# Kernel optimization log

Hardware: AMD Instinct MI355X
Metric: run time of the kernel (lower is better)

## Reference

```python
"""Hybrid bidirectional encoder layer (parallel gated branches), applied to two request batches with the same weights.

Inputs:  x_prompt (BATCH, SEQ, D_MODEL), x_sample (DEC_BATCH, DEC_SEQ, D_MODEL), plus weights.
Outputs: (y_prompt (BATCH, SEQ, D_MODEL), y_sample (DEC_BATCH, DEC_SEQ, D_MODEL)).

Per layer:
  h = RMSNorm(x); z = h @ W_in  (one combined projection, columns split into
      [sgu_u | sgu_v | q | k | v | gate_A | gate_B])
  branch A: chunked spatial gating unit  u * (W_s[g] v_chunk + b[g])  (full 128x128 per group, bidirectional)
  branch B: banded windowed GQA (|i-j| <= 128) with QK-norm, T5 relative bias, per-head sink logit
  x = x + (sigmoid(gate_A) * A + sigmoid(gate_B) * B) @ W_o
  x = x + relu(RMSNorm(x) @ W1)^2 @ W2
"""
import math
import jax, jax.numpy as jnp
from jax import lax

D_MODEL = 1024
BATCH = 8
SEQ = 4096
DEPTH = 1
DEC_BATCH = 8
DEC_SEQ = 8192

CHUNK = 128
SGU_WIDTH = D_MODEL
SGU_GROUPS = 8
SGU_GROUP_DIM = SGU_WIDTH // SGU_GROUPS
N_HEADS = 8
N_KV_HEADS = 2
HEAD_DIM = D_MODEL // N_HEADS
Q_PER_KV = N_HEADS // N_KV_HEADS
WINDOW = 128
BLOCK = 128
N_BUCKETS = 32
MAX_DISTANCE = 128
D_FF = 4 * D_MODEL
EPS = 1e-6
NEG_INF = -1e30
SPLITS = [SGU_WIDTH,
          2 * SGU_WIDTH,
          2 * SGU_WIDTH + N_HEADS * HEAD_DIM,
          2 * SGU_WIDTH + (N_HEADS + N_KV_HEADS) * HEAD_DIM,
          2 * SGU_WIDTH + (N_HEADS + 2 * N_KV_HEADS) * HEAD_DIM,
          2 * SGU_WIDTH + (N_HEADS + 2 * N_KV_HEADS) * HEAD_DIM + D_MODEL]
IN_COLS = SPLITS[-1] + D_MODEL


def rms_norm(x, g):
    xf = x.astype(jnp.float32)
    y = xf * lax.rsqrt(jnp.mean(xf * xf, axis=-1, keepdims=True) + EPS)
    return (y * g.astype(jnp.float32)).astype(x.dtype)


def t5_bucket(rel):
    nb = N_BUCKETS // 2
    max_exact = nb // 2
    ret = jnp.where(rel > 0, nb, 0)
    n = jnp.abs(rel)
    nf = jnp.maximum(n, 1).astype(jnp.float32)
    large = max_exact + (jnp.log(nf / max_exact) / math.log(MAX_DISTANCE / max_exact)
                         * (nb - max_exact)).astype(jnp.int32)
    large = jnp.minimum(large, nb - 1)
    return ret + jnp.where(n < max_exact, n, large)


def sgu_mixer(u, v, g_norm, w_s, b_s):
    B, S, _ = u.shape
    u = jax.nn.gelu(u)
    v = rms_norm(jax.nn.gelu(v), g_norm)
    vc = v.reshape(B, S // CHUNK, CHUNK, SGU_GROUPS, SGU_GROUP_DIM)
    mixed = jnp.einsum('gpq,bnqgc->bnpgc', w_s, vc) + b_s.T[None, None, :, :, None]
    return u * mixed.reshape(B, S, SGU_WIDTH)


def band_blocks(t):
    B, S, K, D = t.shape
    nblk = S // BLOCK
    tp = jnp.pad(t, ((0, 0), (BLOCK, BLOCK), (0, 0), (0, 0))).reshape(B, nblk + 2, BLOCK, K, D)
    return jnp.concatenate([tp[:, :-2], tp[:, 1:-1], tp[:, 2:]], axis=2)


def window_attention(q, k, v, q_g, k_g, sink, rel_bias):
    B, S, _ = q.shape
    nblk = S // BLOCK
    q = rms_norm(q.reshape(B, S, N_HEADS, HEAD_DIM), q_g)
    k = rms_norm(k.reshape(B, S, N_KV_HEADS, HEAD_DIM), k_g)
    v = v.reshape(B, S, N_KV_HEADS, HEAD_DIM)
    qb = q.reshape(B, nblk, BLOCK, N_KV_HEADS, Q_PER_KV, HEAD_DIM)
    kb = band_blocks(k)
    vb = band_blocks(v)
    s = jnp.einsum('bnpkgd,bnrkd->bnkgpr', qb, kb).astype(jnp.float32) * (HEAD_DIM ** -0.5)
    p_idx = jnp.arange(BLOCK, dtype=jnp.int32)[:, None]
    r_idx = jnp.arange(3 * BLOCK, dtype=jnp.int32)[None, :]
    rel = r_idx - BLOCK - p_idx
    bias = rel_bias.astype(jnp.float32)[t5_bucket(rel)]
    bias = jnp.transpose(bias, (2, 0, 1)).reshape(N_KV_HEADS, Q_PER_KV, BLOCK, 3 * BLOCK)
    in_window = jnp.abs(rel) <= WINDOW
    key_pos = (jnp.arange(nblk, dtype=jnp.int32)[:, None] - 1) * BLOCK + r_idx
    in_range = (key_pos >= 0) & (key_pos < S)
    mask = in_window[None, :, :] & in_range[:, None, :]
    s = jnp.where(mask[None, :, None, None, :, :], s + bias[None, None], NEG_INF)
    sink_l = sink.astype(jnp.float32).reshape(N_KV_HEADS, Q_PER_KV)[None, None, :, :, None, None]
    m = jnp.maximum(jnp.max(s, axis=-1, keepdims=True), sink_l)
    e = jnp.exp(s - m)
    probs = e / (jnp.sum(e, axis=-1, keepdims=True) + jnp.exp(sink_l - m))
    o = jnp.einsum('bnkgpr,bnrkd->bnpkgd', probs.astype(vb.dtype), vb)
    return o.reshape(B, S, N_HEADS * HEAD_DIM)


def encoder_layer(x, rel_bias, norm1_g, w_in, sgu_g, w_s, b_s, q_g, k_g, sink, w_o,
                  norm2_g, w_ff1, w_ff2):
    h = rms_norm(x, norm1_g)
    z = h @ w_in
    u, v, q, k, vv, ga, gb = jnp.split(z, SPLITS, axis=-1)
    ya = sgu_mixer(u, v, sgu_g, w_s, b_s)
    yb = window_attention(q, k, vv, q_g, k_g, sink, rel_bias)
    merged = jax.nn.sigmoid(ga) * ya + jax.nn.sigmoid(gb) * yb
    x = x + merged @ w_o
    h2 = rms_norm(x, norm2_g)
    return x + jnp.square(jax.nn.relu(h2 @ w_ff1)) @ w_ff2


def setup_inputs(seed: int = 0) -> dict:
    key = jax.random.key(seed)
    ks = jax.random.split(key, 16)
    f32 = jnp.float32
    nrm = lambda k, shape, s: jax.random.normal(k, shape, f32) * s
    return {
        "x_prompt": nrm(ks[0], (BATCH, SEQ, D_MODEL), 1.0),
        "x_sample": nrm(ks[1], (DEC_BATCH, DEC_SEQ, D_MODEL), 1.0),
        "rel_bias": nrm(ks[2], (N_BUCKETS, N_HEADS), 0.5),
        "norm1_g": 1.0 + nrm(ks[3], (DEPTH, D_MODEL), 0.02),
        "w_in": nrm(ks[4], (DEPTH, D_MODEL, IN_COLS), D_MODEL ** -0.5),
        "sgu_norm_g": 1.0 + nrm(ks[5], (DEPTH, SGU_WIDTH), 0.02),
        "w_spatial": nrm(ks[6], (DEPTH, SGU_GROUPS, CHUNK, CHUNK), CHUNK ** -0.5),
        "b_spatial": 1.0 + nrm(ks[7], (DEPTH, SGU_GROUPS, CHUNK), 0.02),
        "q_norm_g": 1.0 + nrm(ks[8], (DEPTH, HEAD_DIM), 0.02),
        "k_norm_g": 1.0 + nrm(ks[9], (DEPTH, HEAD_DIM), 0.02),
        "sink_logit": nrm(ks[10], (DEPTH, N_HEADS), 0.5),
        "w_o": nrm(ks[11], (DEPTH, D_MODEL, D_MODEL), D_MODEL ** -0.5),
        "norm2_g": 1.0 + nrm(ks[12], (DEPTH, D_MODEL), 0.02),
        "w_ff1": nrm(ks[13], (DEPTH, D_MODEL, D_FF), D_MODEL ** -0.5),
        "w_ff2": nrm(ks[14], (DEPTH, D_FF, D_MODEL), D_FF ** -0.5),
    }


def reference(x_prompt, x_sample, rel_bias, norm1_g, w_in, sgu_norm_g, w_spatial, b_spatial,
              q_norm_g, k_norm_g, sink_logit, w_o, norm2_g, w_ff1, w_ff2):
    def trunk(x):
        for l in range(DEPTH):
            x = encoder_layer(x, rel_bias, norm1_g[l], w_in[l], sgu_norm_g[l], w_spatial[l],
                              b_spatial[l], q_norm_g[l], k_norm_g[l], sink_logit[l], w_o[l],
                              norm2_g[l], w_ff1[l], w_ff2[l])
        return x
    y_prompt = trunk(x_prompt)
    y_sample = trunk(x_sample)
    return (y_prompt, y_sample)
```

## Files before the change

### kernel.hip

```cpp
#include <hip/hip_runtime.h>
#include <hip/hip_cooperative_groups.h>
#include <cstdio>
namespace cg = cooperative_groups;

#define LAS __attribute__((address_space(3)))
typedef unsigned short bf16_t;
typedef short bf16x8 __attribute__((ext_vector_type(8)));
typedef float f32x4 __attribute__((ext_vector_type(4)));
typedef float f32x16 __attribute__((ext_vector_type(16)));
typedef unsigned u32x4 __attribute__((ext_vector_type(4)));
typedef unsigned u32x2 __attribute__((ext_vector_type(2)));

#ifndef N_LAUNCHES
#define N_LAUNCHES 1
#endif

constexpr int MP = 8 * 4096, MS = 8 * 8192, MTOK = MP + MS;
constexpr int DM = 1024, NIN = 5632, DFF = 4096;
constexpr float EPS = 1e-6f;
constexpr float LOG2E = 1.4426950408889634f;
constexpr size_t MiB = 1u << 20;
constexpr size_t WS_WT = 0, WS_WOT = 12 * MiB, WS_W1T = 14 * MiB, WS_W2T = 22 * MiB;
constexpr size_t WS_Q = 32 * MiB;
constexpr size_t WS_U = 224 * MiB;
constexpr size_t WS_SA = 416 * MiB, WS_SB = 608 * MiB;
constexpr size_t WS_K = 800 * MiB;
constexpr size_t WS_VT = 848 * MiB;
constexpr size_t WS_HID = 224 * MiB;
constexpr size_t WS_PART = 992 * MiB;
constexpr size_t WS_END = 1000 * MiB;
constexpr size_t DO_H = 0, DO_GVT = 192 * MiB;

constexpr int KT_PITCH = 272, VT_PITCH = 264;
constexpr int R_KT = 0, R_VT = 34816, R_GV = 68608;
constexpr int EX_WAVE = 17408, EX_T2 = 8704;
constexpr int R_TB = 139264, TB_N = 320, R_RSTD = R_TB + 8 * TB_N * 4, R_RED = R_RSTD + 512;
constexpr int LDS_BYTES = 155648;
static_assert(R_RED + 4096 <= LDS_BYTES, "lds map");

__device__ __forceinline__ unsigned cvt_pk_bf16(float lo, float hi) { unsigned r; asm volatile("v_cvt_pk_bf16_f32 %0, %1, %2" : "=v"(r) : "v"(lo), "v"(hi)); return r; }
__device__ __forceinline__ float bf_lo(unsigned w) { return __uint_as_float(w << 16); }
__device__ __forceinline__ float bf_hi(unsigned w) { return __uint_as_float(w & 0xffff0000u); }
__device__ __forceinline__ float gelu_tanh(float x) { const float t = x * (1.0f + 0.044715f * x * x) * (-2.302208198f); return x * __builtin_amdgcn_rcpf(1.0f + __builtin_amdgcn_exp2f(t)); }
__device__ __forceinline__ float sigmoidf(float x) { return __builtin_amdgcn_rcpf(1.0f + __builtin_amdgcn_exp2f(-LOG2E * x)); }

namespace pg8 {
constexpr int BM = 256, BK = 64, HALF = 128, HTB = HALF * BK * 2, STAGE_BYTES = 8 * HTB, NXCD = 8, WGM = 8;
__host__ __device__ __forceinline__ int lds_byte(int r, int c) { const int st = (r >> 4) * 2 + (c >> 5), rr = r & 15, cc = c & 31, ob = rr * 64 + cc * 2; return st * 1024 + (ob ^ (((ob >> 9) & 1) << 5)); }
__host__ __device__ __forceinline__ void stage_rc(int b, int& R, int& C) { const int st = b / 1024, sb = b % 1024, swz = sb ^ (((sb >> 9) & 1) << 5); R = (st >> 1) * 16 + swz / 64; C = (st & 1) * 32 + (swz % 64) / 2; }
__host__ __device__ __forceinline__ int perm32(int rho) { const int n = rho >> 4, i = rho & 15; return 8 * (i >> 2) + 4 * n + (i & 3); }
struct Unit { int pm, pn; };
struct StaticOrder {
    int nM, nN, nwg, G, c;
    __device__ void init(int M, int N, int G_, int c_) { nM = M / BM; nN = N / BM; nwg = nM * nN; G = G_; c = c_; }
    __device__ bool next(int i, Unit& u) const {
        const long L = (long)i * G + c; if (L >= nwg) return false;
        int wgid = (int)L; { const int q = nwg / NXCD, r = nwg % NXCD, xcd = wgid % NXCD, off = wgid / NXCD; wgid = (xcd < r ? xcd * (q + 1) : r * (q + 1) + (xcd - r) * q) + off; }
        const int nig = WGM * nN, gid = wgid / nig, fm = gid * WGM, gsz = (nM - fm) < WGM ? (nM - fm) : WGM;
        u.pm = fm + ((wgid % nig) % gsz); u.pn = (wgid % nig) / gsz; return true;
    }
};
struct PlainPtrs { const bf16_t* A; const bf16_t* Bt; int K;
    __device__ __forceinline__ void get(const Unit& u, const char*& a, const char*& b) const { a = (const char*)A + (size_t)u.pm * 512 * K; b = (const char*)Bt + (size_t)u.pn * 512 * K; } };

template <class Epi, class Ptrs>
__device__ __forceinline__ void gemm_phase(LAS unsigned char* lds, const int K, const StaticOrder& S, const Ptrs& P, const Epi& E) {
    const int tid = threadIdx.x, wid = __builtin_amdgcn_readfirstlane(tid >> 6), lane = tid & 63, wr = wid >> 2, wc = wid & 3, fr = lane & 15, fq = lane >> 4;
    const int nt = K / BK;
    unsigned voffA[2], voffB[2];
#pragma unroll
    for (int i = 0; i < 2; ++i) { int R, C; stage_rc(tid * 16 + i * 8192, R, C); const int Rb = (R & ~31) + perm32(R & 31);
        voffA[i] = (unsigned)(R * K + C) * 2u; voffB[i] = (unsigned)(Rb * K + C) * 2u; }
    const size_t kstep = (size_t)(BK * 2);
    const size_t hstep = (size_t)HALF * K * 2;
    const unsigned ldsw = (unsigned)wid * 1024u;
    const int aoff = lds_byte(wr * 64 + fr, fq * 8), boff = lds_byte(wc * 32 + fr, fq * 8);
#define PG8_SA(b, h) (((b) * 2 + (h)) * HTB)
#define PG8_SB(b, h) ((4 + (b) * 2 + (h)) * HTB)
#define PG8_STAGE(bufoff, gbase, voff) do { _Pragma("unroll") for (int _i = 0; _i < 2; ++_i) \
        __builtin_amdgcn_global_load_lds((const unsigned*)((const char*)(gbase) + (voff)[_i]), (LAS unsigned*)(lds + (bufoff) + ldsw + _i * 8192), 16, 0, 0); } while (0)
#define PG8_LDA(dst, b, h) do { _Pragma("unroll") for (int m = 0; m < 4; ++m) _Pragma("unroll") for (int k = 0; k < 2; ++k) dst[m][k] = *(const LAS bf16x8*)(lds + PG8_SA(b, h) + aoff + m * 2048 + k * 1024); } while (0)
#define PG8_LDB(dst, b, h) do { _Pragma("unroll") for (int n = 0; n < 2; ++n) _Pragma("unroll") for (int k = 0; k < 2; ++k) dst[n][k] = *(const LAS bf16x8*)(lds + PG8_SB(b, h) + boff + n * 2048 + k * 1024); } while (0)
#define PG8_MMA(ai, bj, At, Bt) do { __builtin_amdgcn_s_setprio(1); _Pragma("unroll") for (int m = 0; m < 4; ++m) _Pragma("unroll") for (int n = 0; n < 2; ++n) _Pragma("unroll") for (int k = 0; k < 2; ++k) \
        acc[ai][bj][m][n] = __builtin_amdgcn_mfma_f32_16x16x32_bf16(Bt[n][k], At[m][k], acc[ai][bj][m][n], 0, 0, 0); __builtin_amdgcn_s_setprio(0); } while (0)
#define PG8_WAIT_V(n) asm volatile("s_waitcnt vmcnt(" #n ")" ::: "memory")
#define PG8_WAIT_L(n) asm volatile("s_waitcnt lgkmcnt(" #n ")" ::: "memory")
#define PG8_BAR __builtin_amdgcn_s_barrier()
#define PG8_SCHED __builtin_amdgcn_sched_barrier(0)
    Unit cur, nxt; int ui = 0;
    if (!S.next(0, cur)) return;
    f32x4 acc[2][2][4][2];
#pragma unroll
    for (int a = 0; a < 2; ++a)
#pragma unroll
        for (int b = 0; b < 2; ++b)
#pragma unroll
            for (int m = 0; m < 4; ++m)
#pragma unroll
                for (int n = 0; n < 2; ++n) acc[a][b][m][n] = (f32x4){0.f, 0.f, 0.f, 0.f};
    bf16x8 At[4][2], B0[2][2], B1[2][2];
    const char* cA; const char* cB; P.get(cur, cA, cB);
    PG8_STAGE(PG8_SB(0, 0), cB, voffB); PG8_STAGE(PG8_SA(0, 0), cA, voffA); PG8_STAGE(PG8_SB(0, 1), cB + hstep, voffB); PG8_STAGE(PG8_SA(0, 1), cA + hstep, voffA);
    if (wr == 1) PG8_BAR;
    PG8_WAIT_V(4); PG8_BAR;
    PG8_STAGE(PG8_SB(1, 0), cB + kstep, voffB); PG8_STAGE(PG8_SA(1, 0), cA + kstep, voffA); PG8_STAGE(PG8_SB(1, 1), cB + hstep + kstep, voffB);
    PG8_WAIT_V(6); PG8_BAR;
    for (;;) {
        const bool has_next = S.next(ui + 1, nxt);
        const char* nA = cA; const char* nB = cB; if (has_next) P.get(nxt, nA, nB);
        for (int t = 0; t < nt; t += 2) {
            const bool last = (t == nt - 2);
            const char* a1 = cA + (size_t)(t + 1) * kstep;
            const char* a2 = last ? nA : cA + (size_t)(t + 2) * kstep; const char* b2 = last ? nB : cB + (size_t)(t + 2) * kstep;
            const char* a3 = a2 + kstep; const char* b3 = b2 + kstep;
            PG8_LDB(B0, 0, 0); PG8_SCHED; PG8_LDA(At, 0, 0); PG8_STAGE(PG8_SA(1, 1), a1 + hstep, voffA);
            PG8_WAIT_L(8); PG8_BAR; PG8_WAIT_L(0); PG8_MMA(0, 0, At, B0); PG8_BAR; PG8_SCHED;
            PG8_LDB(B1, 0, 1); PG8_STAGE(PG8_SB(0, 0), b2, voffB);
            PG8_BAR; PG8_WAIT_L(0); PG8_MMA(0, 1, At, B1); PG8_BAR;
            PG8_LDA(At, 0, 1); PG8_STAGE(PG8_SA(0, 0), a2, voffA);
            PG8_BAR; PG8_WAIT_L(0); PG8_MMA(1, 0, At, B0); PG8_BAR; PG8_SCHED;
            PG8_STAGE(PG8_SB(0, 1), b2 + hstep, voffB);
            PG8_WAIT_V(6); PG8_BAR; PG8_MMA(1, 1, At, B1); PG8_BAR;
            PG8_LDB(B0, 1, 0); PG8_SCHED; PG8_LDA(At, 1, 0); PG8_STAGE(PG8_SA(0, 1), a2 + hstep, voffA);
            PG8_WAIT_L(8); PG8_BAR; PG8_WAIT_L(0); PG8_MMA(0, 0, At, B0); PG8_BAR; PG8_SCHED;
            PG8_LDB(B1, 1, 1); PG8_STAGE(PG8_SB(1, 0), b3, voffB);
            PG8_BAR; PG8_WAIT_L(0); PG8_MMA(0, 1, At, B1); PG8_BAR;
            PG8_LDA(At, 1, 1); PG8_STAGE(PG8_SA(1, 0), a3, voffA);
            PG8_BAR; PG8_WAIT_L(0); PG8_MMA(1, 0, At, B0); PG8_BAR; PG8_SCHED;
            PG8_STAGE(PG8_SB(1, 1), b3 + hstep, voffB);
            PG8_WAIT_V(6); PG8_BAR; PG8_MMA(1, 1, At, B1); PG8_BAR;
        }
        E(acc, cur, wr, wc, fr, fq);
        if (!has_next) break;
#pragma unroll
        for (int a = 0; a < 2; ++a)
#pragma unroll
            for (int b = 0; b < 2; ++b)
#pragma unroll
                for (int m = 0; m < 4; ++m)
#pragma unroll
                    for (int n = 0; n < 2; ++n) acc[a][b][m][n] = (f32x4){0.f, 0.f, 0.f, 0.f};
        cur = nxt; cA = nA; cB = nB; ++ui;
    }
    PG8_WAIT_V(0);
    if (wr == 0) PG8_BAR;
    PG8_BAR;
#undef PG8_SA
#undef PG8_SB
#undef PG8_STAGE
#undef PG8_LDA
#undef PG8_LDB
#undef PG8_MMA
#undef PG8_WAIT_V
#undef PG8_WAIT_L
#undef PG8_BAR
#undef PG8_SCHED
}
}
using pg8::Unit;

struct Args { const float* in[15]; float* out; unsigned char* ws; int ph_lo, ph_hi; };
enum { I_XP = 0, I_XS, I_RELB, I_N1G, I_WIN, I_SGUG, I_WS, I_BS, I_QG, I_KG, I_SINK, I_WO, I_N2G, I_W1, I_W2 };

struct P1Ptrs { const bf16_t* H; const bf16_t* Wt;
    __device__ __forceinline__ void get(const Unit& u, const char*& a, const char*& b) const {
        const char* hp = (const char*)H + (size_t)u.pm * 512 * DM; const char* wp = (const char*)Wt + (size_t)u.pn * 512 * DM;
        if (u.pn < 17) { a = hp; b = wp; } else { a = wp; b = hp; } } };
struct EpiP1 {
    unsigned char* ws; unsigned char* dout;
    __device__ __forceinline__ void operator()(const f32x4 (&acc)[2][2][4][2], const Unit& u, int wr, int wc, int fr, int fq) const {
        bf16_t* base; size_t ld; int row0, col0, act;
        const int pn = u.pn;
        if (pn < 4)       { base = (bf16_t*)(ws + WS_U);  ld = DM;  row0 = u.pm * 256; col0 = pn * 256;        act = 1; }
        else if (pn < 8)  { base = (bf16_t*)(ws + WS_Q);  ld = DM;  row0 = u.pm * 256; col0 = (pn - 4) * 256;  act = 0; }
        else if (pn < 9)  { base = (bf16_t*)(ws + WS_K);  ld = 256; row0 = u.pm * 256; col0 = 0;               act = 0; }
        else if (pn < 13) { base = (bf16_t*)(ws + WS_SA); ld = DM;  row0 = u.pm * 256; col0 = (pn - 9) * 256;  act = 2; }
        else if (pn < 17) { base = (bf16_t*)(ws + WS_SB); ld = DM;  row0 = u.pm * 256; col0 = (pn - 13) * 256; act = 2; }
        else if (pn < 21) { base = (bf16_t*)(dout + DO_GVT); ld = MTOK; row0 = (pn - 17) * 256; col0 = u.pm * 256; act = 1; }
        else              { base = (bf16_t*)(ws + WS_VT); ld = MTOK; row0 = 0; col0 = u.pm * 256; act = 0; }
        const int r0 = row0 + wr * 64 + fr, c0 = col0 + wc * 32 + 8 * fq;
#pragma unroll
        for (int ai = 0; ai < 2; ++ai)
#pragma unroll
            for (int m = 0; m < 4; ++m) { bf16_t* rowp = base + (size_t)(r0 + ai * 128 + m * 16) * ld + c0;
#pragma unroll
                for (int bj = 0; bj < 2; ++bj) { f32x4 v0 = acc[ai][bj][m][0], v1 = acc[ai][bj][m][1];
                    if (act == 1) {
#pragma unroll
                        for (int j = 0; j < 4; ++j) { v0[j] = gelu_tanh(v0[j]); v1[j] = gelu_tanh(v1[j]); } }
                    else if (act == 2) {
#pragma unroll
                        for (int j = 0; j < 4; ++j) { v0[j] = sigmoidf(v0[j]); v1[j] = sigmoidf(v1[j]); } }
                    u32x4 w; w.x = cvt_pk_bf16(v0[0], v0[1]); w.y = cvt_pk_bf16(v0[2], v0[3]); w.z = cvt_pk_bf16(v1[0], v1[1]); w.w = cvt_pk_bf16(v1[2], v1[3]);
                    *(u32x4*)(rowp + bj * 128) = w; } }
    }
};
struct EpiWo {
    const float* xp; const float* xs; float* out; bf16_t* xb; float* part;
    __device__ __forceinline__ void operator()(const f32x4 (&acc)[2][2][4][2], const Unit& u, int wr, int wc, int fr, int fq) const {
        const int row0 = u.pm * 256 + wr * 64 + fr, col0 = u.pn * 256 + wc * 32 + 8 * fq;
        const float* xb0 = (u.pm * 256 < MP) ? xp : xs - (size_t)MP * DM;
#pragma unroll
        for (int ai = 0; ai < 2; ++ai)
#pragma unroll
            for (int m = 0; m < 4; ++m) { const int row = row0 + ai * 128 + m * 16; const size_t off = (size_t)row * DM + col0; float ss = 0.f;
#pragma unroll
                for (int bj = 0; bj < 2; ++bj) {
                    const f32x4 x0 = *(const f32x4*)(xb0 + off + bj * 128), x1 = *(const f32x4*)(xb0 + off + bj * 128 + 4);
                    const f32x4 v0 = acc[ai][bj][m][0] + x0, v1 = acc[ai][bj][m][1] + x1;
                    *(f32x4*)(out + off + bj * 128) = v0; *(f32x4*)(out + off + bj * 128 + 4) = v1;
                    u32x4 w; w.x = cvt_pk_bf16(v0[0], v0[1]); w.y = cvt_pk_bf16(v0[2], v0[3]); w.z = cvt_pk_bf16(v1[0], v1[1]); w.w = cvt_pk_bf16(v1[2], v1[3]);
                    *(u32x4*)(xb + off + bj * 128) = w;
                    ss += (v0[0] * v0[0] + v0[1] * v0[1]) + (v0[2] * v0[2] + v0[3] * v0[3]) + (v1[0] * v1[0] + v1[1] * v1[1]) + (v1[2] * v1[2] + v1[3] * v1[3]); }
                ss += __shfl_xor(ss, 16); ss += __shfl_xor(ss, 32);
                if (fq == 0) part[(size_t)row * 16 + u.pn * 4 + wc] = ss; }
    }
};
struct EpiFF1 {
    const float* part; bf16_t* hid;
    __device__ __forceinline__ void operator()(const f32x4 (&acc)[2][2][4][2], const Unit& u, int wr, int wc, int fr, int fq) const {
        const int row0 = u.pm * 256 + wr * 64 + fr, col0 = u.pn * 256 + wc * 32 + 8 * fq;
#pragma unroll
        for (int ai = 0; ai < 2; ++ai)
#pragma unroll
            for (int m = 0; m < 4; ++m) { const int row = row0 + ai * 128 + m * 16;
                const f32x4* pp = (const f32x4*)(part + (size_t)row * 16); const f32x4 p0 = pp[0], p1 = pp[1], p2 = pp[2], p3 = pp[3];
                const float ss = ((p0[0] + p0[1]) + (p0[2] + p0[3])) + ((p1[0] + p1[1]) + (p1[2] + p1[3])) + ((p2[0] + p2[1]) + (p2[2] + p2[3])) + ((p3[0] + p3[1]) + (p3[2] + p3[3]));
                const float rstd = __builtin_amdgcn_rsqf(ss * (1.0f / DM) + EPS);
                bf16_t* rowp = hid + (size_t)row * DFF + col0;
#pragma unroll
                for (int bj = 0; bj < 2; ++bj) { f32x4 v0 = acc[ai][bj][m][0] * rstd, v1 = acc[ai][bj][m][1] * rstd;
#pragma unroll
                    for (int j = 0; j < 4; ++j) { const float a = fmaxf(v0[j], 0.f), b = fmaxf(v1[j], 0.f); v0[j] = a * a; v1[j] = b * b; }
                    u32x4 w; w.x = cvt_pk_bf16(v0[0], v0[1]); w.y = cvt_pk_bf16(v0[2], v0[3]); w.z = cvt_pk_bf16(v1[0], v1[1]); w.w = cvt_pk_bf16(v1[2], v1[3]);
                    *(u32x4*)(rowp + bj * 128) = w; } }
    }
};
struct EpiFF2 {
    float* out;
    __device__ __forceinline__ void operator()(const f32x4 (&acc)[2][2][4][2], const Unit& u, int wr, int wc, int fr, int fq) const {
        const int row0 = u.pm * 256 + wr * 64 + fr, col0 = u.pn * 256 + wc * 32 + 8 * fq;
#pragma unroll
        for (int ai = 0; ai < 2; ++ai)
#pragma unroll
            for (int m = 0; m < 4; ++m) { float* rowp = out + (size_t)(row0 + ai * 128 + m * 16) * DM + col0;
#pragma unroll
                for (int bj = 0; bj < 2; ++bj) { const f32x4 x0 = *(const f32x4*)(rowp + bj * 128), x1 = *(const f32x4*)(rowp + bj * 128 + 4);
                    *(f32x4*)(rowp + bj * 128) = acc[ai][bj][m][0] + x0; *(f32x4*)(rowp + bj * 128 + 4) = acc[ai][bj][m][1] + x1; } }
    }
};

__device__ __forceinline__ void p0_transpose_item(const float* W, int ldw, int ncols, const float* kscale, bf16_t* WT, int K, int row_off, LAS float* scr, int item, int lane) {
    const int nblk = ncols / 32, kb = item / nblk, nb = item % nblk, k0 = 64 * kb, n0 = 32 * nb;
#pragma unroll 8
    for (int i = 0; i < 32; ++i) { const int kk = 2 * i + (lane >> 5); float v = W[(size_t)(k0 + kk) * ldw + n0 + (lane & 31)]; if (kscale) v *= kscale[k0 + kk]; scr[kk * 33 + (lane & 31)] = v; }
    asm volatile("s_waitcnt lgkmcnt(0)" ::: "memory");
    const int c = lane & 7;
#pragma unroll
    for (int j = 0; j < 4; ++j) { const int n = (lane >> 3) + 8 * j; const LAS float* s = scr + (8 * c) * 33 + n;
        u32x4 o; o.x = cvt_pk_bf16(s[0 * 33], s[1 * 33]); o.y = cvt_pk_bf16(s[2 * 33], s[3 * 33]); o.z = cvt_pk_bf16(s[4 * 33], s[5 * 33]); o.w = cvt_pk_bf16(s[6 * 33], s[7 * 33]);
        *(u32x4*)(WT + (size_t)(row_off + n0 + n) * K + k0 + 8 * c) = o; }
    asm volatile("s_waitcnt lgkmcnt(0)" ::: "memory");
}
__device__ __forceinline__ float wave_sum(float v) {
#pragma unroll
    for (int o = 1; o < 64; o <<= 1) v += __shfl_xor(v, o);
    return v;
}
__device__ __forceinline__ void p0_phase(LAS unsigned char* lds, const Args& a, int vcu, int G, int wave, int lane) {
    LAS float* scr = (LAS float*)(lds + wave * 16384);
    const int gw = vcu * 8 + wave, NGW = G * 8;
    bf16_t* Wt = (bf16_t*)(a.ws + WS_WT);
    const float* win = a.in[I_WIN];
    constexpr int SEG_SRC[7] = {0, 2048, 3072, 3584, 4608, 1024, 3328};
    constexpr int SEG_N[7]   = {1024, 1024, 256, 1024, 1024, 1024, 256};
    constexpr int SEG_DST[7] = {0, 1024, 2048, 2304, 3328, 4352, 5376};
    constexpr int I_IN = 16 * (NIN / 32), I_O = 16 * 32, I_1 = 16 * (DFF / 32), I_2 = 64 * 32;
    for (int it = gw; it < I_IN + I_O + I_1 + I_2; it += NGW) {
        int r = it;
        if (r < I_IN) {
            int src = 0, n = 1024, dst = 0, base = 0, rb = 0; bool found = false;
#pragma unroll
            for (int s = 0; s < 7; ++s) { const int cnt = 16 * (SEG_N[s] / 32); if (!found && r < base + cnt) { found = true; src = SEG_SRC[s]; n = SEG_N[s]; dst = SEG_DST[s]; rb = r - base; } base += cnt; }
            p0_transpose_item(win + src, NIN, n, nullptr, Wt, DM, dst, scr, rb, lane); continue; }
        r -= I_IN;
        if (r < I_O) { p0_transpose_item(a.in[I_WO], DM, DM, nullptr, (bf16_t*)(a.ws + WS_WOT), DM, 0, scr, r, lane); continue; } r -= I_O;
        if (r < I_1) { p0_transpose_item(a.in[I_W1], DFF, DFF, a.in[I_N2G], (bf16_t*)(a.ws + WS_W1T), DM, 0, scr, r, lane); continue; } r -= I_1;
        p0_transpose_item(a.in[I_W2], DM, DM, nullptr, (bf16_t*)(a.ws + WS_W2T), DFF, 0, scr, r, lane);
    }
    bf16_t* H = (bf16_t*)((unsigned char*)a.out + DO_H);
    const f32x4* g4 = (const f32x4*)a.in[I_N1G] + lane;
    f32x4 g[4];
#pragma unroll
    for (int j = 0; j < 4; ++j) g[j] = g4[64 * j];
    for (int m = gw; m < MTOK; m += NGW) {
        const float* xrow = (m < MP) ? a.in[I_XP] + (size_t)m * DM : a.in[I_XS] + (size_t)(m - MP) * DM;
        const f32x4* xr = (const f32x4*)xrow + lane;
        f32x4 v[4]; float s = 0.f;
#pragma unroll
        for (int j = 0; j < 4; ++j) { v[j] = xr[64 * j]; s += (v[j].x * v[j].x + v[j].y * v[j].y) + (v[j].z * v[j].z + v[j].w * v[j].w); }
        const float rstd = __builtin_amdgcn_rsqf(wave_sum(s) * (1.f / DM) + EPS);
        u32x2* o8 = (u32x2*)(H + (size_t)m * DM) + lane;
#pragma unroll
        for (int j = 0; j < 4; ++j) { const f32x4 y = v[j] * rstd * g[j]; u32x2 w; w.x = cvt_pk_bf16(y.x, y.y); w.y = cvt_pk_bf16(y.z, y.w); o8[64 * j] = w; }
    }
}

__device__ __forceinline__ int t5_bucket(int rel) {
    const int n = rel < 0 ? -rel : rel; int b = rel > 0 ? 16 : 0;
    if (n < 8) return b + n;
    int k = (n >= 12) + (n >= 16) + (n >= 23) + (n >= 32) + (n >= 46) + (n >= 64) + (n >= 91);
    return b + 8 + k;
}
__device__ __forceinline__ void p2_phase(LAS unsigned char* lds, const Args& a, int vcu, int G) {
    const int tid = threadIdx.x, wave = __builtin_amdgcn_readfirstlane(tid >> 6), lane = tid & 63, c = lane & 31, h = lane >> 5;
    const int qt = wave & 3, hsel = wave >> 2;
    const bf16_t* Qg = (const bf16_t*)(a.ws + WS_Q); const bf16_t* Kg = (const bf16_t*)(a.ws + WS_K); const bf16_t* VTg = (const bf16_t*)(a.ws + WS_VT);
    const bf16_t* GVTg = (const bf16_t*)((unsigned char*)a.out + DO_GVT);
    bf16_t* Ug = (bf16_t*)(a.ws + WS_U); const bf16_t* SAg = (const bf16_t*)(a.ws + WS_SA); const bf16_t* SBg = (const bf16_t*)(a.ws + WS_SB);
    LAS float* tb = (LAS float*)(lds + R_TB); LAS float* rstd_l = (LAS float*)(lds + R_RSTD); LAS float* red = (LAS float*)(lds + R_RED);
    for (int i = tid; i < 8 * TB_N; i += 512) { const int hd = i / TB_N, rel = (i % TB_N) - 160; const int ar = rel < 0 ? -rel : rel;
        tb[i] = (ar <= 128) ? a.in[I_RELB][t5_bucket(rel) * 8 + hd] * LOG2E : -1e30f; }
    for (int unit = vcu; unit < MTOK / 128; unit += G) {
        const int tok0 = unit * 128;
        int n, nblk; if (unit < MP / 128) { n = unit & 31; nblk = 32; } else { n = (unit - MP / 128) & 63; nblk = 64; }
        { const int tg = tid & 15, cl = tid >> 4; float ss[8];
#pragma unroll
          for (int e = 0; e < 8; ++e) ss[e] = 0.f;
#pragma unroll 4
          for (int i = 0; i < 32; ++i) { const u32x4 w = *(const u32x4*)(GVTg + (size_t)(cl + 32 * i) * MTOK + tok0 + 8 * tg);
#pragma unroll
              for (int e = 0; e < 4; ++e) { const float lo = bf_lo(w[e]), hi = bf_hi(w[e]); ss[2 * e] += lo * lo; ss[2 * e + 1] += hi * hi; } }
#pragma unroll
          for (int e = 0; e < 8; ++e) { ss[e] += __shfl_xor(ss[e], 16); ss[e] += __shfl_xor(ss[e], 32); }
          __syncthreads();
          if (lane < 16) {
#pragma unroll
              for (int e = 0; e < 8; ++e) red[wave * 128 + lane * 8 + e] = ss[e]; }
          __syncthreads();
          if (tid < 128) { float s = 0.f;
#pragma unroll
              for (int w = 0; w < 8; ++w) s += red[w * 128 + tid];
              rstd_l[tid] = __builtin_amdgcn_rsqf(s * (1.0f / 1024.0f) + EPS); }
        }
        for (int pr = 0; pr < 4; ++pr) {
            const int hd = 2 * pr + hsel, kvh = pr >> 1;
            bf16x8 Qf[8];
            { const bf16_t* qrow = Qg + (size_t)(tok0 + 32 * qt + c) * DM + hd * 128 + 8 * h; u32x4 raw[8]; float ss = 0.f;
#pragma unroll
              for (int s = 0; s < 8; ++s) { raw[s] = *(const u32x4*)(qrow + 16 * s);
#pragma unroll
                  for (int e = 0; e < 4; ++e) { const float lo = bf_lo(raw[s][e]), hi = bf_hi(raw[s][e]); ss += lo * lo + hi * hi; } }
              ss += __shfl_xor(ss, 32);
              const float sc = __builtin_amdgcn_rsqf(ss * (1.0f / 128.0f) + EPS) * (0.08838834764831845f * LOG2E);
              const float* qg = a.in[I_QG] + 8 * h;
#pragma unroll
              for (int s = 0; s < 8; ++s) { const f32x4 g0 = *(const f32x4*)(qg + 16 * s), g1 = *(const f32x4*)(qg + 16 * s + 4); u32x4 w;
                  w.x = cvt_pk_bf16(bf_lo(raw[s][0]) * sc * g0[0], bf_hi(raw[s][0]) * sc * g0[1]); w.y = cvt_pk_bf16(bf_lo(raw[s][1]) * sc * g0[2], bf_hi(raw[s][1]) * sc * g0[3]);
                  w.z = cvt_pk_bf16(bf_lo(raw[s][2]) * sc * g1[0], bf_hi(raw[s][2]) * sc * g1[1]); w.w = cvt_pk_bf16(bf_lo(raw[s][3]) * sc * g1[2], bf_hi(raw[s][3]) * sc * g1[3]);
                  Qf[s] = __builtin_bit_cast(bf16x8, w); } }
            float m_run = a.in[I_SINK][hd] * LOG2E, l_run = (h == 0) ? 1.0f : 0.0f;
            f32x16 O[4];
#pragma unroll
            for (int dt = 0; dt < 4; ++dt)
#pragma unroll
                for (int i = 0; i < 16; ++i) O[dt][i] = 0.f;
            bool first = true;
            for (int kb = -1; kb <= 1; ++kb) {
                if (n + kb < 0 || n + kb >= nblk) continue;
                const int ktok0 = tok0 + kb * 128;
                __syncthreads();
#pragma unroll
                for (int i = 0; i < 4; ++i) { const int id = tid + 512 * i, key = id >> 4, ch = id & 15;
                    const u32x4 w = *(const u32x4*)(Kg + (size_t)(ktok0 + key) * 256 + kvh * 128 + ch * 8);
                    float v[8]; float ss = 0.f;
#pragma unroll
                    for (int e = 0; e < 4; ++e) { v[2 * e] = bf_lo(w[e]); v[2 * e + 1] = bf_hi(w[e]); ss += v[2 * e] * v[2 * e] + v[2 * e + 1] * v[2 * e + 1]; }
                    ss += __shfl_xor(ss, 1); ss += __shfl_xor(ss, 2); ss += __shfl_xor(ss, 4); ss += __shfl_xor(ss, 8);
                    const float sc = __builtin_amdgcn_rsqf(ss * (1.0f / 128.0f) + EPS);
                    const f32x4 g0 = *(const f32x4*)(a.in[I_KG] + ch * 8), g1 = *(const f32x4*)(a.in[I_KG] + ch * 8 + 4);
                    u32x4 o; o.x = cvt_pk_bf16(v[0] * sc * g0[0], v[1] * sc * g0[1]); o.y = cvt_pk_bf16(v[2] * sc * g0[2], v[3] * sc * g0[3]);
                    o.z = cvt_pk_bf16(v[4] * sc * g1[0], v[5] * sc * g1[1]); o.w = cvt_pk_bf16(v[6] * sc * g1[2], v[7] * sc * g1[3]);
                    *(LAS u32x4*)(lds + R_KT + key * KT_PITCH + ch * 16) = o; }
#pragma unroll
                for (int i = 0; i < 4; ++i) { const int id = tid + 512 * i, d = id >> 4, ch = id & 15;
                    const u32x4 w = *(const u32x4*)(VTg + (size_t)(kvh * 128 + d) * MTOK + ktok0 + ch * 8);
                    LAS u32x2* p = (LAS u32x2*)(lds + R_VT + d * VT_PITCH + ch * 16); p[0] = (u32x2){w.x, w.y}; p[1] = (u32x2){w.z, w.w}; }
                if (first) { first = false;
#pragma unroll
                    for (int i = 0; i < 8; ++i) { const int id = tid + 512 * i, ci = id >> 4, ch = id & 15;
                        const u32x4 w = *(const u32x4*)(GVTg + (size_t)(pr * 256 + ci) * MTOK + tok0 + ch * 8);
                        *(LAS u32x4*)(lds + R_GV + ci * KT_PITCH + ch * 16) = w; } }
                __syncthreads();
                const int kt_lo = (kb < 0) ? qt : 0, kt_hi = (kb > 0) ? qt : 3;
                for (int kt = kt_lo; kt <= kt_hi; ++kt) {
                    f32x16 s;
#pragma unroll
                    for (int i = 0; i < 16; ++i) s[i] = 0.f;
#pragma unroll
                    for (int s8 = 0; s8 < 8; ++s8) { const bf16x8 kf = *(const LAS bf16x8*)(lds + R_KT + (32 * kt + c) * KT_PITCH + (16 * s8 + 8 * h) * 2);
                        s = __builtin_amdgcn_mfma_f32_32x32x16_bf16(kf, Qf[s8], s, 0, 0, 0); }
                    const LAS float* tbp = tb + hd * TB_N + (kb * 128 + 32 * kt + 4 * h - 32 * qt - c + 160);
                    float mx = -3.0e38f;
#pragma unroll
                    for (int i = 0; i < 16; ++i) { s[i] += tbp[8 * (i >> 2) + (i & 3)]; mx = fmaxf(mx, s[i]); }
                    mx = fmaxf(mx, __shfl_xor(mx, 32));
                    const float m_new = fmaxf(m_run, mx), alpha = __builtin_amdgcn_exp2f(m_run - m_new); m_run = m_new;
                    float ls = 0.f;
#pragma unroll
                    for (int i = 0; i < 16; ++i) { s[i] = __builtin_amdgcn_exp2f(s[i] - m_new); ls += s[i]; }
                    l_run = l_run * alpha + ls;
#pragma unroll
                    for (int dt = 0; dt < 4; ++dt)
#pragma unroll
                        for (int i = 0; i < 16; ++i) O[dt][i] *= alpha;
                    bf16x8 Pf[2];
#pragma unroll
                    for (int s2 = 0; s2 < 2; ++s2) { u32x4 w; w.x = cvt_pk_bf16(s[8 * s2 + 0], s[8 * s2 + 1]); w.y = cvt_pk_bf16(s[8 * s2 + 2], s[8 * s2 + 3]);
                        w.z = cvt_pk_bf16(s[8 * s2 + 4], s[8 * s2 + 5]); w.w = cvt_pk_bf16(s[8 * s2 + 6], s[8 * s2 + 7]); Pf[s2] = __builtin_bit_cast(bf16x8, w); }
#pragma unroll
                    for (int dt = 0; dt < 4; ++dt)
#pragma unroll
                        for (int s2 = 0; s2 < 2; ++s2) { const LAS unsigned char* vp = lds + R_VT + (32 * dt + c) * VT_PITCH + (32 * kt + 16 * s2 + 4 * h) * 2;
                            const u32x2 lo = *(const LAS u32x2*)vp, hi = *(const LAS u32x2*)(vp + 16);
                            const u32x4 w = {lo.x, lo.y, hi.x, hi.y};
                            O[dt] = __builtin_amdgcn_mfma_f32_32x32x16_bf16(__builtin_bit_cast(bf16x8, w), Pf[s2], O[dt], 0, 0, 0); }
                }
            }
            const float inv = __builtin_amdgcn_rcpf(l_run + __shfl_xor(l_run, 32));
            u32x2 t2[4][4];
#pragma unroll
            for (int dt = 0; dt < 4; ++dt)
#pragma unroll
                for (int g4 = 0; g4 < 4; ++g4) { t2[dt][g4].x = cvt_pk_bf16(O[dt][4 * g4] * inv, O[dt][4 * g4 + 1] * inv); t2[dt][g4].y = cvt_pk_bf16(O[dt][4 * g4 + 2] * inv, O[dt][4 * g4 + 3] * inv); }
            bf16x8 Wf[8];
            { const float* wrow = a.in[I_WS] + (size_t)(hd * 128 + 32 * qt + c) * 128 + 8 * h;
#pragma unroll
              for (int s8 = 0; s8 < 8; ++s8) { const f32x4 w0 = *(const f32x4*)(wrow + 16 * s8), w1 = *(const f32x4*)(wrow + 16 * s8 + 4);
                  const f32x4 r0 = *(const LAS f32x4*)(rstd_l + 16 * s8 + 8 * h), r1 = *(const LAS f32x4*)(rstd_l + 16 * s8 + 8 * h + 4);
                  u32x4 w; w.x = cvt_pk_bf16(w0[0] * r0[0], w0[1] * r0[1]); w.y = cvt_pk_bf16(w0[2] * r0[2], w0[3] * r0[3]);
                  w.z = cvt_pk_bf16(w1[0] * r1[0], w1[1] * r1[1]); w.w = cvt_pk_bf16(w1[2] * r1[2], w1[3] * r1[3]); Wf[s8] = __builtin_bit_cast(bf16x8, w); } }
            const float bsp = a.in[I_BS][hd * 128 + 32 * qt + c];
            u32x2 t1[4][4];
#pragma unroll
            for (int ct = 0; ct < 4; ++ct) { f32x16 acc;
#pragma unroll
                for (int i = 0; i < 16; ++i) acc[i] = 0.f;
#pragma unroll
                for (int s8 = 0; s8 < 8; ++s8) { const bf16x8 gf = *(const LAS bf16x8*)(lds + R_GV + (hsel * 128 + 32 * ct + c) * KT_PITCH + (16 * s8 + 8 * h) * 2);
                    acc = __builtin_amdgcn_mfma_f32_32x32x16_bf16(gf, Wf[s8], acc, 0, 0, 0); }
#pragma unroll
                for (int g4 = 0; g4 < 4; ++g4) { const f32x4 gn = *(const f32x4*)(a.in[I_SGUG] + hd * 128 + 32 * ct + 8 * g4 + 4 * h);
                    t1[ct][g4].x = cvt_pk_bf16(acc[4 * g4] * gn[0] + bsp, acc[4 * g4 + 1] * gn[1] + bsp); t1[ct][g4].y = cvt_pk_bf16(acc[4 * g4 + 2] * gn[2] + bsp, acc[4 * g4 + 3] * gn[3] + bsp); } }
            __syncthreads();
            LAS unsigned char* ex = lds + wave * EX_WAVE;
#pragma unroll
            for (int ct = 0; ct < 4; ++ct)
#pragma unroll
                for (int g4 = 0; g4 < 4; ++g4) { const int off = c * KT_PITCH + (32 * ct + 8 * g4 + 4 * h) * 2;
                    *(LAS u32x2*)(ex + off) = t1[ct][g4]; *(LAS u32x2*)(ex + EX_T2 + off) = t2[ct][g4]; }
            asm volatile("s_waitcnt lgkmcnt(0)" ::: "memory");
#pragma unroll 2
            for (int k = 0; k < 8; ++k) { const int id = lane + 64 * k, tl = id >> 4, ch8 = id & 15;
                const u32x4 a1 = *(const LAS u32x4*)(ex + tl * KT_PITCH + ch8 * 16), a2 = *(const LAS u32x4*)(ex + EX_T2 + tl * KT_PITCH + ch8 * 16);
                const size_t go = (size_t)(tok0 + 32 * qt + tl) * DM + hd * 128 + ch8 * 8;
                const u32x4 uu = *(const u32x4*)(Ug + go), sa = *(const u32x4*)(SAg + go), sb = *(const u32x4*)(SBg + go);
                u32x4 o;
#pragma unroll
                for (int e = 0; e < 4; ++e) {
                    const float lo = bf_lo(sa[e]) * (bf_lo(uu[e]) * bf_lo(a1[e])) + bf_lo(sb[e]) * bf_lo(a2[e]);
                    const float hi = bf_hi(sa[e]) * (bf_hi(uu[e]) * bf_hi(a1[e])) + bf_hi(sb[e]) * bf_hi(a2[e]);
                    o[e] = cvt_pk_bf16(lo, hi); }
                *(u32x4*)(Ug + go) = o; }
        }
    }
    __syncthreads();
}

__global__ void __launch_bounds__(512, 2) fwd_megakernel(Args a) {
    extern __shared__ __attribute__((aligned(16))) unsigned char shm[];
    LAS unsigned char* lds = (LAS unsigned char*)shm;
    const int tid = threadIdx.x, lane = tid & 63, wave = __builtin_amdgcn_readfirstlane(tid >> 6);
    const int G = gridDim.x, bx = blockIdx.x;
    const int vcu = (G % 8 == 0) ? (bx % 8) * (G / 8) + bx / 8 : bx;
    const int lo = a.ph_lo, hi = a.ph_hi;
#define IN(k) (lo <= (k) && (k) < hi)
#define SEAM(k) do { if (IN(k) && IN((k) + 1)) { cg::this_grid().sync(); } } while (0)
    if (IN(0)) { p0_phase(lds, a, vcu, G, wave, lane); __syncthreads(); }
    SEAM(0);
    if (IN(1)) {
        pg8::StaticOrder S; S.init(MTOK, NIN, G, bx);
        P1Ptrs P{(const bf16_t*)((unsigned char*)a.out + DO_H), (const bf16_t*)(a.ws + WS_WT)};
        EpiP1 E{a.ws, (unsigned char*)a.out};
        pg8::gemm_phase(lds, DM, S, P, E);
    }
    SEAM(1);
    if (IN(2)) p2_phase(lds, a, vcu, G);
    SEAM(2);
    if (IN(3)) {
        pg8::StaticOrder S; S.init(MTOK, DM, G, bx);
        pg8::PlainPtrs P{(const bf16_t*)(a.ws + WS_U), (const bf16_t*)(a.ws + WS_WOT), DM};
        EpiWo E{a.in[I_XP], a.in[I_XS], a.out, (bf16_t*)(a.ws + WS_Q), (float*)(a.ws + WS_PART)};
        pg8::gemm_phase(lds, DM, S, P, E);
    }
    SEAM(3);
    if (IN(4)) {
        pg8::StaticOrder S; S.init(MTOK, DFF, G, bx);
        pg8::PlainPtrs P{(const bf16_t*)(a.ws + WS_Q), (const bf16_t*)(a.ws + WS_W1T), DM};
        EpiFF1 E{(const float*)(a.ws + WS_PART), (bf16_t*)(a.ws + WS_HID)};
        pg8::gemm_phase(lds, DM, S, P, E);
    }
    SEAM(4);
    if (IN(5)) {
        pg8::StaticOrder S; S.init(MTOK, DM, G, bx);
        pg8::PlainPtrs P{(const bf16_t*)(a.ws + WS_HID), (const bf16_t*)(a.ws + WS_W2T), DFF};
        EpiFF2 E{a.out};
        pg8::gemm_phase(lds, DFF, S, P, E);
    }
#undef IN
#undef SEAM
}

extern "C" void kernel_launch(void* const* d_in, const int* in_sizes, int n_in, void* d_out, int out_size, void* d_ws, size_t ws_size, hipStream_t stream) {
    static int grid = 0;
    if (grid == 0) {
        if (n_in != 15 || out_size != MTOK * DM || ws_size < WS_END) { fprintf(stderr, "kernel_launch: unexpected shapes (n_in %d out %d ws %zu)\n", n_in, out_size, ws_size); grid = -1; return; }
        int dev = 0, cus = 0, per_cu = 0;
        hipGetDevice(&dev); hipDeviceGetAttribute(&cus, hipDeviceAttributeMultiprocessorCount, dev);
        if (hipFuncSetAttribute((const void*)fwd_megakernel, hipFuncAttributeMaxDynamicSharedMemorySize, LDS_BYTES) != hipSuccess) { fprintf(stderr, "kernel_launch: hipFuncSetAttribute failed\n"); grid = -1; return; }
        hipOccupancyMaxActiveBlocksPerMultiprocessor(&per_cu, (const void*)fwd_megakernel, 512, LDS_BYTES);
        if (per_cu < 1) { fprintf(stderr, "kernel_launch: occupancy query says %d blocks/CU\n", per_cu); per_cu = 1; }
        (void)hipGetLastError();
        grid = cus * per_cu;
    }
    if (grid < 0) return;
    Args a{};
    for (int i = 0; i < 15; ++i) a.in[i] = (const float*)d_in[i];
    a.out = (float*)d_out; a.ws = (unsigned char*)d_ws;
    if (N_LAUNCHES == 1) {
        a.ph_lo = 0; a.ph_hi = 6;
        void* args[] = {&a};
        hipError_t e = hipLaunchCooperativeKernel((const void*)fwd_megakernel, dim3(grid), dim3(512), args, LDS_BYTES, stream);
        if (e != hipSuccess) fprintf(stderr, "cooperative launch failed: %s (grid %d)\n", hipGetErrorString(e), grid);
    } else {
        for (int p = 0; p < 6; ++p) { a.ph_lo = p; a.ph_hi = p + 1; hipLaunchKernelGGL(fwd_megakernel, dim3(grid), dim3(512), LDS_BYTES, stream, a); }
    }
}
```

Baseline: 3.789 ms.

## Carry bf16 residual, defer FF norm scale to FF2, prefetch attention K/V

```diff
diff --git a/kernel.hip b/kernel.hip
--- a/kernel.hip
+++ b/kernel.hip
@@ -11,6 +11,9 @@
 typedef unsigned u32x4 __attribute__((ext_vector_type(4)));
 typedef unsigned u32x2 __attribute__((ext_vector_type(2)));
 
+#ifndef PROBE_DUP
+#define PROBE_DUP -1
+#endif
 #ifndef N_LAUNCHES
 #define N_LAUNCHES 1
 #endif
@@ -130,7 +133,7 @@
             PG8_STAGE(PG8_SB(1, 1), b3 + hstep, voffB);
             PG8_WAIT_V(6); PG8_BAR; PG8_MMA(1, 1, At, B1); PG8_BAR;
         }
-        E(acc, cur, wr, wc, fr, fq);
+        E(acc, cur, ui, wr, wc, fr, fq);
         if (!has_next) break;
 #pragma unroll
         for (int a = 0; a < 2; ++a)
@@ -168,7 +171,7 @@
         if (u.pn < 17) { a = hp; b = wp; } else { a = wp; b = hp; } } };
 struct EpiP1 {
     unsigned char* ws; unsigned char* dout;
-    __device__ __forceinline__ void operator()(const f32x4 (&acc)[2][2][4][2], const Unit& u, int wr, int wc, int fr, int fq) const {
+    __device__ __forceinline__ void operator()(const f32x4 (&acc)[2][2][4][2], const Unit& u, int ui, int wr, int wc, int fr, int fq) const {
         bf16_t* base; size_t ld; int row0, col0, act;
         const int pn = u.pn;
         if (pn < 4)       { base = (bf16_t*)(ws + WS_U);  ld = DM;  row0 = u.pm * 256; col0 = pn * 256;        act = 1; }
@@ -196,57 +199,67 @@
     }
 };
 struct EpiWo {
-    const float* xp; const float* xs; float* out; bf16_t* xb; float* part;
-    __device__ __forceinline__ void operator()(const f32x4 (&acc)[2][2][4][2], const Unit& u, int wr, int wc, int fr, int fq) const {
+    const float* xp; const float* xs; bf16_t* xb; float* part;
+    __device__ __forceinline__ void operator()(const f32x4 (&acc)[2][2][4][2], const Unit& u, int ui, int wr, int wc, int fr, int fq) const {
         const int row0 = u.pm * 256 + wr * 64 + fr, col0 = u.pn * 256 + wc * 32 + 8 * fq;
         const float* xb0 = (u.pm * 256 < MP) ? xp : xs - (size_t)MP * DM;
 #pragma unroll
-        for (int ai = 0; ai < 2; ++ai)
+        for (int ai = 0; ai < 2; ++ai) {
+            f32x4 xv[4][2][2];
+#pragma unroll
+            for (int m = 0; m < 4; ++m)
+#pragma unroll
+                for (int bj = 0; bj < 2; ++bj) { const float* p = xb0 + (size_t)(row0 + ai * 128 + m * 16) * DM + col0 + bj * 128; xv[m][bj][0] = *(const f32x4*)p; xv[m][bj][1] = *(const f32x4*)(p + 4); }
 #pragma unroll
             for (int m = 0; m < 4; ++m) { const int row = row0 + ai * 128 + m * 16; const size_t off = (size_t)row * DM + col0; float ss = 0.f;
 #pragma unroll
                 for (int bj = 0; bj < 2; ++bj) {
-                    const f32x4 x0 = *(const f32x4*)(xb0 + off + bj * 128), x1 = *(const f32x4*)(xb0 + off + bj * 128 + 4);
-                    const f32x4 v0 = acc[ai][bj][m][0] + x0, v1 = acc[ai][bj][m][1] + x1;
-                    *(f32x4*)(out + off + bj * 128) = v0; *(f32x4*)(out + off + bj * 128 + 4) = v1;
+                    const f32x4 v0 = acc[ai][bj][m][0] + xv[m][bj][0], v1 = acc[ai][bj][m][1] + xv[m][bj][1];
                     u32x4 w; w.x = cvt_pk_bf16(v0[0], v0[1]); w.y = cvt_pk_bf16(v0[2], v0[3]); w.z = cvt_pk_bf16(v1[0], v1[1]); w.w = cvt_pk_bf16(v1[2], v1[3]);
                     *(u32x4*)(xb + off + bj * 128) = w;
                     ss += (v0[0] * v0[0] + v0[1] * v0[1]) + (v0[2] * v0[2] + v0[3] * v0[3]) + (v1[0] * v1[0] + v1[1] * v1[1]) + (v1[2] * v1[2] + v1[3] * v1[3]); }
                 ss += __shfl_xor(ss, 16); ss += __shfl_xor(ss, 32);
                 if (fq == 0) part[(size_t)row * 16 + u.pn * 4 + wc] = ss; }
+        }
     }
 };
 struct EpiFF1 {
-    const float* part; bf16_t* hid;
-    __device__ __forceinline__ void operator()(const f32x4 (&acc)[2][2][4][2], const Unit& u, int wr, int wc, int fr, int fq) const {
+    bf16_t* hid;
+    __device__ __forceinline__ void operator()(const f32x4 (&acc)[2][2][4][2], const Unit& u, int ui, int wr, int wc, int fr, int fq) const {
         const int row0 = u.pm * 256 + wr * 64 + fr, col0 = u.pn * 256 + wc * 32 + 8 * fq;
 #pragma unroll
         for (int ai = 0; ai < 2; ++ai)
 #pragma unroll
-            for (int m = 0; m < 4; ++m) { const int row = row0 + ai * 128 + m * 16;
-                const f32x4* pp = (const f32x4*)(part + (size_t)row * 16); const f32x4 p0 = pp[0], p1 = pp[1], p2 = pp[2], p3 = pp[3];
-                const float ss = ((p0[0] + p0[1]) + (p0[2] + p0[3])) + ((p1[0] + p1[1]) + (p1[2] + p1[3])) + ((p2[0] + p2[1]) + (p2[2] + p2[3])) + ((p3[0] + p3[1]) + (p3[2] + p3[3]));
-                const float rstd = __builtin_amdgcn_rsqf(ss * (1.0f / DM) + EPS);
-                bf16_t* rowp = hid + (size_t)row * DFF + col0;
-#pragma unroll
-                for (int bj = 0; bj < 2; ++bj) { f32x4 v0 = acc[ai][bj][m][0] * rstd, v1 = acc[ai][bj][m][1] * rstd;
+            for (int m = 0; m < 4; ++m) { bf16_t* rowp = hid + (size_t)(row0 + ai * 128 + m * 16) * DFF + col0;
+#pragma unroll
+                for (int bj = 0; bj < 2; ++bj) { f32x4 v0 = acc[ai][bj][m][0], v1 = acc[ai][bj][m][1];
 #pragma unroll
                     for (int j = 0; j < 4; ++j) { const float a = fmaxf(v0[j], 0.f), b = fmaxf(v1[j], 0.f); v0[j] = a * a; v1[j] = b * b; }
                     u32x4 w; w.x = cvt_pk_bf16(v0[0], v0[1]); w.y = cvt_pk_bf16(v0[2], v0[3]); w.z = cvt_pk_bf16(v1[0], v1[1]); w.w = cvt_pk_bf16(v1[2], v1[3]);
                     *(u32x4*)(rowp + bj * 128) = w; } }
     }
 };
+constexpr int R_FF2TAB = 131072;
 struct EpiFF2 {
-    float* out;
-    __device__ __forceinline__ void operator()(const f32x4 (&acc)[2][2][4][2], const Unit& u, int wr, int wc, int fr, int fq) const {
-        const int row0 = u.pm * 256 + wr * 64 + fr, col0 = u.pn * 256 + wc * 32 + 8 * fq;
+    float* out; const bf16_t* xb; const LAS float* tab;
+    __device__ __forceinline__ void operator()(const f32x4 (&acc)[2][2][4][2], const Unit& u, int ui, int wr, int wc, int fr, int fq) const {
+        const int rl0 = wr * 64 + fr, col0 = u.pn * 256 + wc * 32 + 8 * fq;
+        u32x4 xv[2][4][2];
 #pragma unroll
         for (int ai = 0; ai < 2; ++ai)
 #pragma unroll
-            for (int m = 0; m < 4; ++m) { float* rowp = out + (size_t)(row0 + ai * 128 + m * 16) * DM + col0;
-#pragma unroll
-                for (int bj = 0; bj < 2; ++bj) { const f32x4 x0 = *(const f32x4*)(rowp + bj * 128), x1 = *(const f32x4*)(rowp + bj * 128 + 4);
-                    *(f32x4*)(rowp + bj * 128) = acc[ai][bj][m][0] + x0; *(f32x4*)(rowp + bj * 128 + 4) = acc[ai][bj][m][1] + x1; } }
+            for (int m = 0; m < 4; ++m)
+#pragma unroll
+                for (int bj = 0; bj < 2; ++bj) xv[ai][m][bj] = *(const u32x4*)(xb + (size_t)(u.pm * 256 + rl0 + ai * 128 + m * 16) * DM + col0 + bj * 128);
+#pragma unroll
+        for (int ai = 0; ai < 2; ++ai)
+#pragma unroll
+            for (int m = 0; m < 4; ++m) { const int rl = rl0 + ai * 128 + m * 16; float* rowp = out + (size_t)(u.pm * 256 + rl) * DM + col0;
+                const float r2 = tab[ui * 256 + rl];
+#pragma unroll
+                for (int bj = 0; bj < 2; ++bj) { const u32x4 x = xv[ai][m][bj];
+                    const f32x4 x0 = {bf_lo(x.x), bf_hi(x.x), bf_lo(x.y), bf_hi(x.y)}, x1 = {bf_lo(x.z), bf_hi(x.z), bf_lo(x.w), bf_hi(x.w)};
+                    *(f32x4*)(rowp + bj * 128) = acc[ai][bj][m][0] * r2 + x0; *(f32x4*)(rowp + bj * 128 + 4) = acc[ai][bj][m][1] * r2 + x1; } }
     }
 };
 
@@ -312,121 +325,146 @@
     int k = (n >= 12) + (n >= 16) + (n >= 23) + (n >= 32) + (n >= 46) + (n >= 64) + (n >= 91);
     return b + 8 + k;
 }
-__device__ __forceinline__ void p2_phase(LAS unsigned char* lds, const Args& a, int vcu, int G) {
+__device__ __forceinline__ u32x4 ldg16(const void* ubase, unsigned voff) { return *(const u32x4*)((const char*)ubase + voff); }
+__device__ __forceinline__ void p2_unit_info(int unit, int& tok0, int& kb_lo, int& kb_hi) {
+    tok0 = unit * 128; int n, nblk; if (unit < MP / 128) { n = unit & 31; nblk = 32; } else { n = (unit - MP / 128) & 63; nblk = 64; }
+    kb_lo = (n > 0) ? -1 : 0; kb_hi = (n < nblk - 1) ? 1 : 0;
+}
+__device__ __forceinline__ void p2_phase(LAS unsigned char* lds, const Args& a, int vcu, int G, bf16_t* Mout) {
     const int tid = threadIdx.x, wave = __builtin_amdgcn_readfirstlane(tid >> 6), lane = tid & 63, c = lane & 31, h = lane >> 5;
     const int qt = wave & 3, hsel = wave >> 2;
     const bf16_t* Qg = (const bf16_t*)(a.ws + WS_Q); const bf16_t* Kg = (const bf16_t*)(a.ws + WS_K); const bf16_t* VTg = (const bf16_t*)(a.ws + WS_VT);
     const bf16_t* GVTg = (const bf16_t*)((unsigned char*)a.out + DO_GVT);
-    bf16_t* Ug = (bf16_t*)(a.ws + WS_U); const bf16_t* SAg = (const bf16_t*)(a.ws + WS_SA); const bf16_t* SBg = (const bf16_t*)(a.ws + WS_SB);
+    const bf16_t* Ug = (const bf16_t*)(a.ws + WS_U); const bf16_t* SAg = (const bf16_t*)(a.ws + WS_SA); const bf16_t* SBg = (const bf16_t*)(a.ws + WS_SB);
     LAS float* tb = (LAS float*)(lds + R_TB); LAS float* rstd_l = (LAS float*)(lds + R_RSTD); LAS float* red = (LAS float*)(lds + R_RED);
+    constexpr int NU = MTOK / 128;
     for (int i = tid; i < 8 * TB_N; i += 512) { const int hd = i / TB_N, rel = (i % TB_N) - 160; const int ar = rel < 0 ? -rel : rel;
         tb[i] = (ar <= 128) ? a.in[I_RELB][t5_bucket(rel) * 8 + hd] * LOG2E : -1e30f; }
-    for (int unit = vcu; unit < MTOK / 128; unit += G) {
-        const int tok0 = unit * 128;
-        int n, nblk; if (unit < MP / 128) { n = unit & 31; nblk = 32; } else { n = (unit - MP / 128) & 63; nblk = 64; }
-        { const int tg = tid & 15, cl = tid >> 4; float ss[8];
-#pragma unroll
-          for (int e = 0; e < 8; ++e) ss[e] = 0.f;
-#pragma unroll 4
-          for (int i = 0; i < 32; ++i) { const u32x4 w = *(const u32x4*)(GVTg + (size_t)(cl + 32 * i) * MTOK + tok0 + 8 * tg);
-#pragma unroll
-              for (int e = 0; e < 4; ++e) { const float lo = bf_lo(w[e]), hi = bf_hi(w[e]); ss[2 * e] += lo * lo; ss[2 * e + 1] += hi * hi; } }
-#pragma unroll
-          for (int e = 0; e < 8; ++e) { ss[e] += __shfl_xor(ss[e], 16); ss[e] += __shfl_xor(ss[e], 32); }
-          __syncthreads();
-          if (lane < 16) {
-#pragma unroll
-              for (int e = 0; e < 8; ++e) red[wave * 128 + lane * 8 + e] = ss[e]; }
-          __syncthreads();
-          if (tid < 128) { float s = 0.f;
-#pragma unroll
-              for (int w = 0; w < 8; ++w) s += red[w * 128 + tid];
-              rstd_l[tid] = __builtin_amdgcn_rsqf(s * (1.0f / 1024.0f) + EPS); }
+    if (vcu >= NU) { __syncthreads(); return; }
+    const int srow = tid >> 4, sch = tid & 15;
+    const f32x4 kg0 = *(const f32x4*)(a.in[I_KG] + sch * 8), kg1 = *(const f32x4*)(a.in[I_KG] + sch * 8 + 4);
+    u32x4 Kraw[4], Vraw[4];
+    const unsigned offK = (unsigned)(srow * 256 + sch * 8) * 2u, offV = (unsigned)(srow * MTOK + sch * 8) * 2u;
+    const unsigned offGV = (unsigned)((lane >> 4) * MTOK + (((lane & 15) ^ ((4 * wave + (lane >> 4)) & 15)) * 8)) * 2u;
+    const unsigned offQ = (unsigned)(c * DM + 8 * h) * 2u, offP0 = (unsigned)((tid >> 4) * MTOK + 8 * (tid & 15)) * 2u, offC = (unsigned)((lane >> 4) * DM + (lane & 15) * 8) * 2u;
+#define P2_PREFETCH(u_tok0, u_pr, u_kb) do { const int _kt0 = (u_tok0) + (u_kb) * 128, _kvh = (u_pr) >> 1; \
+        const char* _kb0 = (const char*)(Kg + (size_t)_kt0 * 256 + _kvh * 128); const char* _vb0 = (const char*)(VTg + (size_t)(_kvh * 128) * MTOK + _kt0); \
+        _Pragma("unroll") for (int i = 0; i < 4; ++i) Kraw[i] = ldg16(_kb0 + (size_t)i * (32 * 256 * 2), offK); \
+        _Pragma("unroll") for (int i = 0; i < 4; ++i) Vraw[i] = ldg16(_vb0 + (size_t)i * ((size_t)32 * MTOK * 2), offV); } while (0)
+    { int t0_, lo_, hi_; p2_unit_info(vcu, t0_, lo_, hi_); P2_PREFETCH(t0_, 0, lo_); }
+    for (int unit = vcu; unit < NU; unit += G) {
+        int tok0, kb_lo, kb_hi; p2_unit_info(unit, tok0, kb_lo, kb_hi);
+        {
+            float ss[8];
+#pragma unroll
+            for (int e = 0; e < 8; ++e) ss[e] = 0.f;
+#pragma unroll 8
+            for (int i = 0; i < 32; ++i) { const u32x4 w = ldg16((const char*)(GVTg + tok0) + (size_t)i * ((size_t)32 * MTOK * 2), offP0);
+#pragma unroll
+                for (int e = 0; e < 4; ++e) { const float lo = bf_lo(w[e]), hi = bf_hi(w[e]); ss[2 * e] += lo * lo; ss[2 * e + 1] += hi * hi; } }
+#pragma unroll
+            for (int e = 0; e < 8; ++e) { ss[e] += __shfl_xor(ss[e], 16); ss[e] += __shfl_xor(ss[e], 32); }
+            __syncthreads();
+            if (lane < 16) {
+#pragma unroll
+                for (int e = 0; e < 8; ++e) red[wave * 128 + lane * 8 + e] = ss[e]; }
+            __syncthreads();
+            if (tid < 128) { float s = 0.f;
+#pragma unroll
+                for (int w = 0; w < 8; ++w) s += red[w * 128 + tid];
+                rstd_l[tid] = __builtin_amdgcn_rsqf(s * (1.0f / 1024.0f) + EPS); }
         }
         for (int pr = 0; pr < 4; ++pr) {
-            const int hd = 2 * pr + hsel, kvh = pr >> 1;
-            bf16x8 Qf[8];
-            { const bf16_t* qrow = Qg + (size_t)(tok0 + 32 * qt + c) * DM + hd * 128 + 8 * h; u32x4 raw[8]; float ss = 0.f;
-#pragma unroll
-              for (int s = 0; s < 8; ++s) { raw[s] = *(const u32x4*)(qrow + 16 * s);
-#pragma unroll
-                  for (int e = 0; e < 4; ++e) { const float lo = bf_lo(raw[s][e]), hi = bf_hi(raw[s][e]); ss += lo * lo + hi * hi; } }
-              ss += __shfl_xor(ss, 32);
-              const float sc = __builtin_amdgcn_rsqf(ss * (1.0f / 128.0f) + EPS) * (0.08838834764831845f * LOG2E);
-              const float* qg = a.in[I_QG] + 8 * h;
-#pragma unroll
-              for (int s = 0; s < 8; ++s) { const f32x4 g0 = *(const f32x4*)(qg + 16 * s), g1 = *(const f32x4*)(qg + 16 * s + 4); u32x4 w;
-                  w.x = cvt_pk_bf16(bf_lo(raw[s][0]) * sc * g0[0], bf_hi(raw[s][0]) * sc * g0[1]); w.y = cvt_pk_bf16(bf_lo(raw[s][1]) * sc * g0[2], bf_hi(raw[s][1]) * sc * g0[3]);
-                  w.z = cvt_pk_bf16(bf_lo(raw[s][2]) * sc * g1[0], bf_hi(raw[s][2]) * sc * g1[1]); w.w = cvt_pk_bf16(bf_lo(raw[s][3]) * sc * g1[2], bf_hi(raw[s][3]) * sc * g1[3]);
-                  Qf[s] = __builtin_bit_cast(bf16x8, w); } }
-            float m_run = a.in[I_SINK][hd] * LOG2E, l_run = (h == 0) ? 1.0f : 0.0f;
-            f32x16 O[4];
+        const int hd = 2 * pr + hsel;
+        bf16x8 Qf[8]; f32x16 O[4]; float m_run, l_run;
+        {
+            const char* qb = (const char*)(Qg + (size_t)(tok0 + 32 * qt) * DM + hd * 128); u32x4 raw[8]; float ss = 0.f;
+#pragma unroll
+            for (int s = 0; s < 8; ++s) raw[s] = ldg16(qb + 32 * s, offQ);
+#pragma unroll
+            for (int s = 0; s < 8; ++s)
+#pragma unroll
+                for (int e = 0; e < 4; ++e) { const float lo = bf_lo(raw[s][e]), hi = bf_hi(raw[s][e]); ss += lo * lo + hi * hi; }
+            ss += __shfl_xor(ss, 32);
+            const float sc = __builtin_amdgcn_rsqf(ss * (1.0f / 128.0f) + EPS) * (0.08838834764831845f * LOG2E);
+            const float* qg = a.in[I_QG] + 8 * h;
+#pragma unroll
+            for (int s = 0; s < 8; ++s) { const f32x4 g0 = *(const f32x4*)(qg + 16 * s), g1 = *(const f32x4*)(qg + 16 * s + 4); u32x4 w;
+                w.x = cvt_pk_bf16(bf_lo(raw[s][0]) * sc * g0[0], bf_hi(raw[s][0]) * sc * g0[1]); w.y = cvt_pk_bf16(bf_lo(raw[s][1]) * sc * g0[2], bf_hi(raw[s][1]) * sc * g0[3]);
+                w.z = cvt_pk_bf16(bf_lo(raw[s][2]) * sc * g1[0], bf_hi(raw[s][2]) * sc * g1[1]); w.w = cvt_pk_bf16(bf_lo(raw[s][3]) * sc * g1[2], bf_hi(raw[s][3]) * sc * g1[3]);
+                Qf[s] = __builtin_bit_cast(bf16x8, w); }
+            m_run = a.in[I_SINK][hd] * LOG2E; l_run = (h == 0) ? 1.0f : 0.0f;
 #pragma unroll
             for (int dt = 0; dt < 4; ++dt)
 #pragma unroll
                 for (int i = 0; i < 16; ++i) O[dt][i] = 0.f;
-            bool first = true;
-            for (int kb = -1; kb <= 1; ++kb) {
-                if (n + kb < 0 || n + kb >= nblk) continue;
-                const int ktok0 = tok0 + kb * 128;
-                __syncthreads();
-#pragma unroll
-                for (int i = 0; i < 4; ++i) { const int id = tid + 512 * i, key = id >> 4, ch = id & 15;
-                    const u32x4 w = *(const u32x4*)(Kg + (size_t)(ktok0 + key) * 256 + kvh * 128 + ch * 8);
-                    float v[8]; float ss = 0.f;
-#pragma unroll
-                    for (int e = 0; e < 4; ++e) { v[2 * e] = bf_lo(w[e]); v[2 * e + 1] = bf_hi(w[e]); ss += v[2 * e] * v[2 * e] + v[2 * e + 1] * v[2 * e + 1]; }
-                    ss += __shfl_xor(ss, 1); ss += __shfl_xor(ss, 2); ss += __shfl_xor(ss, 4); ss += __shfl_xor(ss, 8);
-                    const float sc = __builtin_amdgcn_rsqf(ss * (1.0f / 128.0f) + EPS);
-                    const f32x4 g0 = *(const f32x4*)(a.in[I_KG] + ch * 8), g1 = *(const f32x4*)(a.in[I_KG] + ch * 8 + 4);
-                    u32x4 o; o.x = cvt_pk_bf16(v[0] * sc * g0[0], v[1] * sc * g0[1]); o.y = cvt_pk_bf16(v[2] * sc * g0[2], v[3] * sc * g0[3]);
-                    o.z = cvt_pk_bf16(v[4] * sc * g1[0], v[5] * sc * g1[1]); o.w = cvt_pk_bf16(v[6] * sc * g1[2], v[7] * sc * g1[3]);
-                    *(LAS u32x4*)(lds + R_KT + key * KT_PITCH + ch * 16) = o; }
-#pragma unroll
-                for (int i = 0; i < 4; ++i) { const int id = tid + 512 * i, d = id >> 4, ch = id & 15;
-                    const u32x4 w = *(const u32x4*)(VTg + (size_t)(kvh * 128 + d) * MTOK + ktok0 + ch * 8);
-                    LAS u32x2* p = (LAS u32x2*)(lds + R_VT + d * VT_PITCH + ch * 16); p[0] = (u32x2){w.x, w.y}; p[1] = (u32x2){w.z, w.w}; }
-                if (first) { first = false;
-#pragma unroll
-                    for (int i = 0; i < 8; ++i) { const int id = tid + 512 * i, ci = id >> 4, ch = id & 15;
-                        const u32x4 w = *(const u32x4*)(GVTg + (size_t)(pr * 256 + ci) * MTOK + tok0 + ch * 8);
-                        *(LAS u32x4*)(lds + R_GV + ci * KT_PITCH + ch * 16) = w; } }
-                __syncthreads();
-                const int kt_lo = (kb < 0) ? qt : 0, kt_hi = (kb > 0) ? qt : 3;
-                for (int kt = kt_lo; kt <= kt_hi; ++kt) {
-                    f32x16 s;
-#pragma unroll
-                    for (int i = 0; i < 16; ++i) s[i] = 0.f;
-#pragma unroll
-                    for (int s8 = 0; s8 < 8; ++s8) { const bf16x8 kf = *(const LAS bf16x8*)(lds + R_KT + (32 * kt + c) * KT_PITCH + (16 * s8 + 8 * h) * 2);
-                        s = __builtin_amdgcn_mfma_f32_32x32x16_bf16(kf, Qf[s8], s, 0, 0, 0); }
-                    const LAS float* tbp = tb + hd * TB_N + (kb * 128 + 32 * kt + 4 * h - 32 * qt - c + 160);
-                    float mx = -3.0e38f;
-#pragma unroll
-                    for (int i = 0; i < 16; ++i) { s[i] += tbp[8 * (i >> 2) + (i & 3)]; mx = fmaxf(mx, s[i]); }
-                    mx = fmaxf(mx, __shfl_xor(mx, 32));
-                    const float m_new = fmaxf(m_run, mx), alpha = __builtin_amdgcn_exp2f(m_run - m_new); m_run = m_new;
-                    float ls = 0.f;
-#pragma unroll
-                    for (int i = 0; i < 16; ++i) { s[i] = __builtin_amdgcn_exp2f(s[i] - m_new); ls += s[i]; }
-                    l_run = l_run * alpha + ls;
+        }
+        for (int kb = kb_lo; kb <= kb_hi; ++kb) {
+        asm volatile("s_waitcnt vmcnt(0)" ::: "memory");
+        __syncthreads();
+#pragma unroll
+        for (int i = 0; i < 4; ++i) { const u32x4 w = Kraw[i]; float v[8]; float ss = 0.f;
+#pragma unroll
+            for (int e = 0; e < 4; ++e) { v[2 * e] = bf_lo(w[e]); v[2 * e + 1] = bf_hi(w[e]); ss += v[2 * e] * v[2 * e] + v[2 * e + 1] * v[2 * e + 1]; }
+            ss += __shfl_xor(ss, 1); ss += __shfl_xor(ss, 2); ss += __shfl_xor(ss, 4); ss += __shfl_xor(ss, 8);
+            const float sc = __builtin_amdgcn_rsqf(ss * (1.0f / 128.0f) + EPS);
+            u32x4 o; o.x = cvt_pk_bf16(v[0] * sc * kg0[0], v[1] * sc * kg0[1]); o.y = cvt_pk_bf16(v[2] * sc * kg0[2], v[3] * sc * kg0[3]);
+            o.z = cvt_pk_bf16(v[4] * sc * kg1[0], v[5] * sc * kg1[1]); o.w = cvt_pk_bf16(v[6] * sc * kg1[2], v[7] * sc * kg1[3]);
+            *(LAS u32x4*)(lds + R_KT + (srow + 32 * i) * KT_PITCH + sch * 16) = o; }
+#pragma unroll
+        for (int i = 0; i < 4; ++i) { const u32x4 w = Vraw[i]; LAS u32x2* p = (LAS u32x2*)(lds + R_VT + (srow + 32 * i) * VT_PITCH + sch * 16); p[0] = (u32x2){w.x, w.y}; p[1] = (u32x2){w.z, w.w}; }
+        if (kb == kb_lo) {
+#pragma unroll
+            for (int i = 0; i < 8; ++i) {
+                __builtin_amdgcn_global_load_lds((const unsigned*)((const char*)(GVTg + (size_t)(pr * 256 + 32 * i + 4 * wave) * MTOK + tok0) + offGV), (LAS unsigned*)(lds + R_GV + (32 * i + 4 * wave) * 256), 16, 0, 0); } }
+        int nunit = unit, npr = pr, nkb = kb + 1, ntok0 = tok0, nkb_lo = kb_lo, nkb_hi = kb_hi;
+        if (nkb > kb_hi) { npr = pr + 1; if (npr == 4) { npr = 0; nunit = unit + G; if (nunit < NU) p2_unit_info(nunit, ntok0, nkb_lo, nkb_hi); } nkb = nkb_lo; }
+        const bool has_next = nunit < NU;
+        if (has_next) P2_PREFETCH(ntok0, npr, nkb);
+        __syncthreads();
+        {
+            const int kt_lo = (kb < 0) ? qt : 0, kt_hi = (kb > 0) ? qt : 3;
+            for (int kt = kt_lo; kt <= kt_hi; ++kt) {
+                f32x16 s;
+#pragma unroll
+                for (int i = 0; i < 16; ++i) s[i] = 0.f;
+#pragma unroll
+                for (int s8 = 0; s8 < 8; ++s8) { const bf16x8 kf = *(const LAS bf16x8*)(lds + R_KT + (32 * kt + c) * KT_PITCH + (16 * s8 + 8 * h) * 2);
+                    s = __builtin_amdgcn_mfma_f32_32x32x16_bf16(kf, Qf[s8], s, 0, 0, 0); }
+                __builtin_amdgcn_sched_barrier(0);
+                const LAS float* tbp = tb + hd * TB_N + (kb * 128 + 32 * kt + 4 * h - 32 * qt - c + 160);
+                float mx = -3.0e38f;
+#pragma unroll
+                for (int i = 0; i < 16; ++i) { s[i] += tbp[8 * (i >> 2) + (i & 3)]; mx = fmaxf(mx, s[i]); }
+                mx = fmaxf(mx, __shfl_xor(mx, 32));
+                const float m_new = fmaxf(m_run, mx), alpha = __builtin_amdgcn_exp2f(m_run - m_new); m_run = m_new;
+                float ls = 0.f;
+#pragma unroll
+                for (int i = 0; i < 16; ++i) { s[i] = __builtin_amdgcn_exp2f(s[i] - m_new); ls += s[i]; }
+                l_run = l_run * alpha + ls;
+                if (__builtin_amdgcn_ballot_w64(alpha != 1.0f) != 0ull) {
 #pragma unroll
                     for (int dt = 0; dt < 4; ++dt)
 #pragma unroll
-                        for (int i = 0; i < 16; ++i) O[dt][i] *= alpha;
-                    bf16x8 Pf[2];
-#pragma unroll
-                    for (int s2 = 0; s2 < 2; ++s2) { u32x4 w; w.x = cvt_pk_bf16(s[8 * s2 + 0], s[8 * s2 + 1]); w.y = cvt_pk_bf16(s[8 * s2 + 2], s[8 * s2 + 3]);
-                        w.z = cvt_pk_bf16(s[8 * s2 + 4], s[8 * s2 + 5]); w.w = cvt_pk_bf16(s[8 * s2 + 6], s[8 * s2 + 7]); Pf[s2] = __builtin_bit_cast(bf16x8, w); }
-#pragma unroll
-                    for (int dt = 0; dt < 4; ++dt)
-#pragma unroll
-                        for (int s2 = 0; s2 < 2; ++s2) { const LAS unsigned char* vp = lds + R_VT + (32 * dt + c) * VT_PITCH + (32 * kt + 16 * s2 + 4 * h) * 2;
-                            const u32x2 lo = *(const LAS u32x2*)vp, hi = *(const LAS u32x2*)(vp + 16);
-                            const u32x4 w = {lo.x, lo.y, hi.x, hi.y};
-                            O[dt] = __builtin_amdgcn_mfma_f32_32x32x16_bf16(__builtin_bit_cast(bf16x8, w), Pf[s2], O[dt], 0, 0, 0); }
-                }
+                        for (int i = 0; i < 16; ++i) O[dt][i] *= alpha; }
+                bf16x8 Pf[2];
+#pragma unroll
+                for (int s2 = 0; s2 < 2; ++s2) { u32x4 w; w.x = cvt_pk_bf16(s[8 * s2 + 0], s[8 * s2 + 1]); w.y = cvt_pk_bf16(s[8 * s2 + 2], s[8 * s2 + 3]);
+                    w.z = cvt_pk_bf16(s[8 * s2 + 4], s[8 * s2 + 5]); w.w = cvt_pk_bf16(s[8 * s2 + 6], s[8 * s2 + 7]); Pf[s2] = __builtin_bit_cast(bf16x8, w); }
+                __builtin_amdgcn_sched_barrier(0);
+#pragma unroll
+                for (int dt = 0; dt < 4; ++dt) {
+                    if (dt == 2) __builtin_amdgcn_sched_barrier(0);
+#pragma unroll
+                    for (int s2 = 0; s2 < 2; ++s2) { const LAS unsigned char* vp = lds + R_VT + (32 * dt + c) * VT_PITCH + (32 * kt + 16 * s2 + 4 * h) * 2;
+                        const u32x2 lo = *(const LAS u32x2*)vp, hi = *(const LAS u32x2*)(vp + 16);
+                        const u32x4 w = {lo.x, lo.y, hi.x, hi.y};
+                        O[dt] = __builtin_amdgcn_mfma_f32_32x32x16_bf16(__builtin_bit_cast(bf16x8, w), Pf[s2], O[dt], 0, 0, 0); } }
+                __builtin_amdgcn_sched_barrier(0);
             }
+        }
+        }
+        {
             const float inv = __builtin_amdgcn_rcpf(l_run + __shfl_xor(l_run, 32));
             u32x2 t2[4][4];
 #pragma unroll
@@ -447,11 +485,13 @@
 #pragma unroll
                 for (int i = 0; i < 16; ++i) acc[i] = 0.f;
 #pragma unroll
-                for (int s8 = 0; s8 < 8; ++s8) { const bf16x8 gf = *(const LAS bf16x8*)(lds + R_GV + (hsel * 128 + 32 * ct + c) * KT_PITCH + (16 * s8 + 8 * h) * 2);
+                for (int s8 = 0; s8 < 8; ++s8) { const int grow = hsel * 128 + 32 * ct + c; const bf16x8 gf = *(const LAS bf16x8*)(lds + R_GV + grow * 256 + (((2 * s8 + h) ^ (grow & 15)) * 16));
                     acc = __builtin_amdgcn_mfma_f32_32x32x16_bf16(gf, Wf[s8], acc, 0, 0, 0); }
 #pragma unroll
                 for (int g4 = 0; g4 < 4; ++g4) { const f32x4 gn = *(const f32x4*)(a.in[I_SGUG] + hd * 128 + 32 * ct + 8 * g4 + 4 * h);
                     t1[ct][g4].x = cvt_pk_bf16(acc[4 * g4] * gn[0] + bsp, acc[4 * g4 + 1] * gn[1] + bsp); t1[ct][g4].y = cvt_pk_bf16(acc[4 * g4 + 2] * gn[2] + bsp, acc[4 * g4 + 3] * gn[3] + bsp); } }
+            const int tl0 = lane >> 4, ch8 = lane & 15;
+            const size_t gu0 = ((size_t)(tok0 + 32 * qt) * DM + hd * 128) * 2;
             __syncthreads();
             LAS unsigned char* ex = lds + wave * EX_WAVE;
 #pragma unroll
@@ -460,22 +500,29 @@
                 for (int g4 = 0; g4 < 4; ++g4) { const int off = c * KT_PITCH + (32 * ct + 8 * g4 + 4 * h) * 2;
                     *(LAS u32x2*)(ex + off) = t1[ct][g4]; *(LAS u32x2*)(ex + EX_T2 + off) = t2[ct][g4]; }
             asm volatile("s_waitcnt lgkmcnt(0)" ::: "memory");
-#pragma unroll 2
-            for (int k = 0; k < 8; ++k) { const int id = lane + 64 * k, tl = id >> 4, ch8 = id & 15;
-                const u32x4 a1 = *(const LAS u32x4*)(ex + tl * KT_PITCH + ch8 * 16), a2 = *(const LAS u32x4*)(ex + EX_T2 + tl * KT_PITCH + ch8 * 16);
-                const size_t go = (size_t)(tok0 + 32 * qt + tl) * DM + hd * 128 + ch8 * 8;
-                const u32x4 uu = *(const u32x4*)(Ug + go), sa = *(const u32x4*)(SAg + go), sb = *(const u32x4*)(SBg + go);
-                u32x4 o;
-#pragma unroll
-                for (int e = 0; e < 4; ++e) {
-                    const float lo = bf_lo(sa[e]) * (bf_lo(uu[e]) * bf_lo(a1[e])) + bf_lo(sb[e]) * bf_lo(a2[e]);
-                    const float hi = bf_hi(sa[e]) * (bf_hi(uu[e]) * bf_hi(a1[e])) + bf_hi(sb[e]) * bf_hi(a2[e]);
-                    o[e] = cvt_pk_bf16(lo, hi); }
-                *(u32x4*)(Ug + go) = o; }
-        }
-    }
+#pragma unroll 1
+            for (int bt = 0; bt < 2; ++bt) {
+                u32x4 cu[4], ca[4], cb[4];
+#pragma unroll
+                for (int k = 0; k < 4; ++k) { const size_t go = gu0 + (size_t)(16 * bt + 4 * k) * DM * 2; cu[k] = ldg16((const char*)Ug + go, offC); ca[k] = ldg16((const char*)SAg + go, offC); cb[k] = ldg16((const char*)SBg + go, offC); }
+#pragma unroll
+                for (int k = 0; k < 4; ++k) { const int tl = tl0 + 4 * k + 16 * bt;
+                    const u32x4 a1 = *(const LAS u32x4*)(ex + tl * KT_PITCH + ch8 * 16), a2 = *(const LAS u32x4*)(ex + EX_T2 + tl * KT_PITCH + ch8 * 16);
+                    u32x4 o;
+#pragma unroll
+                    for (int e = 0; e < 4; ++e) {
+                        const float lo = bf_lo(ca[k][e]) * (bf_lo(cu[k][e]) * bf_lo(a1[e])) + bf_lo(cb[k][e]) * bf_lo(a2[e]);
+                        const float hi = bf_hi(ca[k][e]) * (bf_hi(cu[k][e]) * bf_hi(a1[e])) + bf_hi(cb[k][e]) * bf_hi(a2[e]);
+                        o[e] = cvt_pk_bf16(lo, hi); }
+                    *(u32x4*)((char*)Mout + gu0 + (size_t)(4 * k + 16 * bt) * DM * 2 + offC) = o; }
+            }
+        }
+        }
+    }
+#undef P2_PREFETCH
     __syncthreads();
 }
+
 
 __global__ void __launch_bounds__(512, 2) fwd_megakernel(Args a) {
     extern __shared__ __attribute__((aligned(16))) unsigned char shm[];
@@ -486,35 +533,41 @@
     const int lo = a.ph_lo, hi = a.ph_hi;
 #define IN(k) (lo <= (k) && (k) < hi)
 #define SEAM(k) do { if (IN(k) && IN((k) + 1)) { cg::this_grid().sync(); } } while (0)
-    if (IN(0)) { p0_phase(lds, a, vcu, G, wave, lane); __syncthreads(); }
+    if (IN(0)) for (int rep = (PROBE_DUP == 0 ? 0 : 1); rep < 2; ++rep) { p0_phase(lds, a, vcu, G, wave, lane); __syncthreads(); }
     SEAM(0);
-    if (IN(1)) {
+    if (IN(1)) for (int rep = (PROBE_DUP == 1 ? 0 : 1); rep < 2; ++rep) {
         pg8::StaticOrder S; S.init(MTOK, NIN, G, bx);
         P1Ptrs P{(const bf16_t*)((unsigned char*)a.out + DO_H), (const bf16_t*)(a.ws + WS_WT)};
         EpiP1 E{a.ws, (unsigned char*)a.out};
         pg8::gemm_phase(lds, DM, S, P, E);
     }
     SEAM(1);
-    if (IN(2)) p2_phase(lds, a, vcu, G);
+    if (IN(2)) for (int rep = (PROBE_DUP == 2 ? 0 : 1); rep < 2; ++rep) p2_phase(lds, a, vcu, G, rep == 0 ? (bf16_t*)((unsigned char*)a.out + DO_H) : (bf16_t*)(a.ws + WS_U));
     SEAM(2);
-    if (IN(3)) {
+    if (IN(3)) for (int rep = (PROBE_DUP == 3 ? 0 : 1); rep < 2; ++rep) {
         pg8::StaticOrder S; S.init(MTOK, DM, G, bx);
         pg8::PlainPtrs P{(const bf16_t*)(a.ws + WS_U), (const bf16_t*)(a.ws + WS_WOT), DM};
-        EpiWo E{a.in[I_XP], a.in[I_XS], a.out, (bf16_t*)(a.ws + WS_Q), (float*)(a.ws + WS_PART)};
+        EpiWo E{a.in[I_XP], a.in[I_XS], (bf16_t*)(a.ws + WS_Q), (float*)(a.ws + WS_PART)};
         pg8::gemm_phase(lds, DM, S, P, E);
     }
     SEAM(3);
-    if (IN(4)) {
+    if (IN(4)) for (int rep = (PROBE_DUP == 4 ? 0 : 1); rep < 2; ++rep) {
         pg8::StaticOrder S; S.init(MTOK, DFF, G, bx);
         pg8::PlainPtrs P{(const bf16_t*)(a.ws + WS_Q), (const bf16_t*)(a.ws + WS_W1T), DM};
-        EpiFF1 E{(const float*)(a.ws + WS_PART), (bf16_t*)(a.ws + WS_HID)};
+        EpiFF1 E{(bf16_t*)(a.ws + WS_HID)};
         pg8::gemm_phase(lds, DM, S, P, E);
     }
     SEAM(4);
-    if (IN(5)) {
+    if (IN(5)) for (int rep = (PROBE_DUP == 5 ? 0 : 1); rep < 2; ++rep) {
         pg8::StaticOrder S; S.init(MTOK, DM, G, bx);
         pg8::PlainPtrs P{(const bf16_t*)(a.ws + WS_HID), (const bf16_t*)(a.ws + WS_W2T), DFF};
-        EpiFF2 E{a.out};
+        LAS float* tab = (LAS float*)(lds + R_FF2TAB);
+        for (int i = 0; i < 8; ++i) { Unit u; if (!S.next(i, u)) break;
+            if (tid < 256) { const f32x4* pp = (const f32x4*)((const float*)(a.ws + WS_PART) + (size_t)(u.pm * 256 + tid) * 16); const f32x4 p0 = pp[0], p1 = pp[1], p2 = pp[2], p3 = pp[3];
+                const float ss = ((p0[0] + p0[1]) + (p0[2] + p0[3])) + ((p1[0] + p1[1]) + (p1[2] + p1[3])) + ((p2[0] + p2[1]) + (p2[2] + p2[3])) + ((p3[0] + p3[1]) + (p3[2] + p3[3]));
+                tab[i * 256 + tid] = __builtin_amdgcn_rcpf(ss * (1.0f / DM) + EPS); } }
+        __syncthreads();
+        EpiFF2 E{a.out, (const bf16_t*)(a.ws + WS_Q), tab};
         pg8::gemm_phase(lds, DFF, S, P, E);
     }
 #undef IN
```

After: 3.472 ms. -8.4%, faster.
